# Optimization experiments

Measured on AMD Instinct MI355X. Metric: run time of the kernel, lower is better.

The kernel has to match this reference:

```python
import math
import jax, jax.numpy as jnp
from jax import lax
import numpy as np

D_MODEL = 1024
BATCH = 8
SEQ = 2048
DEPTH = 2
DEC_BATCH = 128
DEC_SEQ = 4

HEAD_DIM = 128
MIX_WIDTH = D_MODEL // 2
N_HEADS = MIX_WIDTH // HEAD_DIM
N_BRANCH = 3
CONV_W = 4
D_FF = 4 * D_MODEL
CHUNK = 64
EPS = 1e-6

_SPLIT_SIZES = [MIX_WIDTH] * 4 + [N_HEADS] * 2 \
    + [MIX_WIDTH] * 4 + [N_HEADS] * 2 \
    + [MIX_WIDTH] * 4 \
    + [D_MODEL] * N_BRANCH
IN_COLS = sum(_SPLIT_SIZES)


def rmsnorm(x, w):
    xf = x.astype(jnp.float32)
    y = xf * lax.rsqrt(jnp.mean(xf * xf, -1, keepdims=True) + EPS)
    return (y * w.astype(jnp.float32)).astype(x.dtype)


def head_rms(x):
    return x * lax.rsqrt(jnp.mean(x * x, -1, keepdims=True) + EPS)


def l2n(x):
    return x * lax.rsqrt(jnp.sum(x * x, -1, keepdims=True) + EPS)


def heads(x):
    b, t, _ = x.shape
    return x.reshape(b, t, N_HEADS, HEAD_DIM).transpose(0, 2, 1, 3)


def unheads(x):
    b, h, t, d = x.shape
    return x.transpose(0, 2, 1, 3).reshape(b, t, h * d)


def to_chunks(x, c):
    b, h, t = x.shape[:3]
    x = x.reshape(b, h, t // c, c, *x.shape[3:])
    return jnp.moveaxis(x, 2, 0)


def from_chunks(y):
    y = jnp.moveaxis(y, 0, 2)
    return y.reshape(y.shape[0], y.shape[1], -1, *y.shape[4:])


def split_cols(proj):
    idx = [int(i) for i in np.cumsum(_SPLIT_SIZES)[:-1]]
    return jnp.split(proj, idx, axis=-1)


def mlstm_scan(q, k, v, i_log, f_log, C0, n0, m0):
    t_len = q.shape[2]
    c = math.gcd(t_len, CHUNK)
    causal = jnp.tril(jnp.ones((c, c), bool))

    def step(carry, inp):
        C, n, m = carry
        qc, kc, vc, ic, fc = inp
        b = jnp.cumsum(fc, -1)
        a = b + m[..., None]
        D = b[..., :, None] - b[..., None, :] + ic[..., None, :]
        D = jnp.where(causal, D, -jnp.inf)
        mt = jnp.maximum(a, jnp.max(D, -1))
        P = jnp.einsum('bhtd,bhsd->bhts', qc, kc) * jnp.exp(D - mt[..., None])
        w_st = jnp.exp(a - mt)
        num = jnp.einsum('bhts,bhsv->bhtv', P, vc) + w_st[..., None] * jnp.einsum('bhtk,bhkv->bhtv', qc, C)
        den = jnp.sum(P, -1) + w_st * jnp.einsum('bhtk,bhk->bht', qc, n)
        h = num / jnp.maximum(jnp.abs(den), jnp.exp(-mt))[..., None]
        m_new = mt[..., -1]
        ws = jnp.exp(D[..., -1, :] - m_new[..., None])
        wc = jnp.exp(a[..., -1] - m_new)
        C_new = wc[..., None, None] * C + jnp.einsum('bhs,bhsk,bhsv->bhkv', ws, kc, vc)
        n_new = wc[..., None] * n + jnp.einsum('bhs,bhsk->bhk', ws, kc)
        return (C_new, n_new, m_new), h

    xs = tuple(to_chunks(z, c) for z in (q, k, v, i_log, f_log))
    (C, n, m), h = lax.scan(step, (C0, n0, m0), xs)
    return from_chunks(h), C, n, m


def gdn_scan(q, k, v, beta, logg, S0):
    t_len = q.shape[2]
    dv = v.shape[-1]
    c = math.gcd(t_len, CHUNK)
    incl = jnp.tril(jnp.ones((c, c), bool))
    strict = jnp.tril(jnp.ones((c, c), bool), -1)
    eye = jnp.eye(c, dtype=jnp.float32)

    def step(S, inp):
        qc, kc, vc, bc, gc = inp
        G = jnp.cumsum(gc, -1)
        decay = jnp.exp(jnp.where(incl, G[..., :, None] - G[..., None, :], -jnp.inf))
        kk = jnp.einsum('bhtd,bhsd->bhts', kc, kc)
        A = eye + jnp.where(strict, bc[..., :, None] * kk * decay, 0.0)
        rhs = jnp.concatenate([bc[..., None] * vc, (bc * jnp.exp(G))[..., None] * kc], -1)
        sol = lax.linalg.triangular_solve(A, rhs, left_side=True, lower=True, unit_diagonal=True)
        u, w = sol[..., :dv], sol[..., dv:]
        v_new = u - jnp.einsum('bhtk,bhkv->bhtv', w, S)
        qk = jnp.einsum('bhtd,bhsd->bhts', qc, kc) * decay
        o = jnp.einsum('bhtk,bhkv->bhtv', qc * jnp.exp(G)[..., None], S) \
            + jnp.einsum('bhts,bhsv->bhtv', qk, v_new)
        GL = G[..., -1]
        S_new = jnp.exp(GL)[..., None, None] * S \
            + jnp.einsum('bhsk,bhsv->bhkv', kc * jnp.exp(GL[..., None] - G)[..., None], v_new)
        return S_new, o

    xs = tuple(to_chunks(z, c) for z in (q, k, v, beta, logg))
    S, o = lax.scan(step, S0, xs)
    return from_chunks(o), S


def hgrn_scan(q, k, v, f_log, S0):
    t_len = q.shape[2]
    c = math.gcd(t_len, CHUNK)
    incl = jnp.tril(jnp.ones((c, c), bool))

    def step(S, inp):
        qc, kc, vc, fc = inp
        Bc = jnp.cumsum(fc, 2)
        diff = Bc[:, :, :, None, :] - Bc[:, :, None, :, :]
        diff = jnp.where(incl[..., None], diff, -jnp.inf)
        A = jnp.einsum('bhtk,bhsk,bhtsk->bhts', qc, kc, jnp.exp(diff))
        o = jnp.einsum('bhtk,bhkv->bhtv', qc * jnp.exp(Bc), S) + jnp.einsum('bhts,bhsv->bhtv', A, vc)
        BL = Bc[:, :, -1]
        S_new = jnp.exp(BL)[..., None] * S \
            + jnp.einsum('bhsk,bhsv->bhkv', kc * jnp.exp(BL[:, :, None] - Bc), vc)
        return S_new, o

    xs = tuple(to_chunks(z, c) for z in (q, k, v, f_log))
    S, o = lax.scan(step, S0, xs)
    return from_chunks(o), S


def mixer(xn, p, st):
    f32 = jnp.float32
    t_len = xn.shape[1]
    proj = jnp.einsum('btd,dc->btc', xn, p['w_in']).astype(f32)
    (ml_q, ml_k, ml_v, ml_o, ml_i, ml_f,
     gd_q, gd_k, gd_v, gd_z, gd_b, gd_a,
     hg_q, hg_f, hg_i, hg_g,
     gate_a, gate_b, gate_c) = split_cols(proj)
    C0, n0, m0, S0_gd, conv0, S0_hg = st

    i_log = jnp.swapaxes(ml_i + p['ml_i_bias'].astype(f32), 1, 2)
    f_log = jnp.swapaxes(jax.nn.log_sigmoid(ml_f + p['ml_f_bias'].astype(f32)), 1, 2)
    h, C1, n1, m1 = mlstm_scan(heads(ml_q), heads(ml_k) * HEAD_DIM ** -0.5, heads(ml_v),
                               i_log, f_log, C0.astype(f32), n0.astype(f32), m0.astype(f32))
    y_ml = unheads(head_rms(h)) * p['ml_norm_w'].astype(f32) * jax.nn.sigmoid(ml_o)

    qkv = jnp.concatenate([gd_q, gd_k, gd_v], -1)
    buf = jnp.concatenate([conv0.astype(f32), qkv], 1)
    cw = p['gd_conv_w'].astype(f32)
    conv = sum(buf[:, j:j + t_len] * cw[j] for j in range(CONV_W))
    conv = jax.nn.silu(conv)
    conv1 = buf[:, t_len:]
    cq, ck, cv = jnp.split(conv, 3, axis=-1)
    beta = jnp.swapaxes(jax.nn.sigmoid(gd_b), 1, 2)
    logg = jnp.swapaxes(-jnp.exp(p['gd_A_log'].astype(f32))
                        * jax.nn.softplus(gd_a + p['gd_dt_bias'].astype(f32)), 1, 2)
    o_gd, S1_gd = gdn_scan(l2n(heads(cq)) * HEAD_DIM ** -0.5, l2n(heads(ck)), heads(cv),
                           beta, logg, S0_gd.astype(f32))
    y_gd = unheads(head_rms(o_gd) * p['gd_norm_w'].astype(f32)) * jax.nn.silu(gd_z)

    lb = p['hg_lb'].astype(f32)
    g_f = lb + (1.0 - lb) * jax.nn.sigmoid(hg_f)
    k_hg = (1.0 - lb) * jax.nn.sigmoid(-hg_f)
    o_hg, S1_hg = hgrn_scan(heads(jax.nn.silu(hg_q)), heads(k_hg), heads(hg_i),
                            heads(jnp.log(g_f)), S0_hg.astype(f32))
    y_hg = rmsnorm(unheads(o_hg), p['hg_norm_w']) * jax.nn.silu(hg_g)

    ys = jnp.stack([y_ml, y_gd, y_hg], 2)
    br = jnp.einsum('btnw,nwd->btnd', ys, p['w_branch'].astype(f32))
    gates = jax.nn.sigmoid(jnp.stack([gate_a, gate_b, gate_c], 2))
    merged = jnp.sum(gates * br, 2).astype(xn.dtype)
    out = jnp.einsum('btd,de->bte', merged, p['w_out'])
    return out, (C1, n1, m1, S1_gd, conv1, S1_hg)


def run_group(x, states, params):
    new = [[] for _ in range(len(states))]
    for l in range(DEPTH):
        p = {name: arr[l] for name, arr in params.items()}
        mix, st = mixer(rmsnorm(x, p['norm1_w']), p, tuple(s[l] for s in states))
        x = x + mix
        xn = rmsnorm(x, p['norm2_w'])
        hid = jnp.square(jax.nn.relu(xn @ p['w_up']))
        x = x + hid @ p['w_down']
        for lst, s in zip(new, st):
            lst.append(s)
    return x, tuple(jnp.stack(s) for s in new)


def setup_inputs(seed: int = 0) -> dict:
    key = jax.random.key(seed)
    ks = iter(jax.random.split(key, 32))

    def nrm(shape, s):
        return jax.random.normal(next(ks), shape, jnp.float32) * s

    W, H, Dh, D = MIX_WIDTH, N_HEADS, HEAD_DIM, D_MODEL
    dt = jnp.exp(jax.random.uniform(next(ks), (DEPTH, H), jnp.float32, math.log(1e-3), math.log(1e-1)))
    inp = {}
    inp['x_prompt'] = nrm((BATCH, SEQ, D), 1.0)
    inp['x_sample'] = nrm((DEC_BATCH, DEC_SEQ, D), 1.0)
    inp['state_mlstm_C'] = nrm((DEPTH, DEC_BATCH, H, Dh, Dh), 0.3)
    inp['state_mlstm_n'] = nrm((DEPTH, DEC_BATCH, H, Dh), 0.3)
    inp['state_mlstm_m'] = nrm((DEPTH, DEC_BATCH, H), 1.0)
    inp['state_gdn_S'] = nrm((DEPTH, DEC_BATCH, H, Dh, Dh), 0.3)
    inp['state_gdn_conv'] = nrm((DEPTH, DEC_BATCH, CONV_W - 1, 3 * W), 1.0)
    inp['state_hgrn_S'] = nrm((DEPTH, DEC_BATCH, H, Dh, Dh), 0.5)
    inp['norm1_w'] = 1.0 + nrm((DEPTH, D), 0.1)
    inp['w_in'] = nrm((DEPTH, D, IN_COLS), D ** -0.5)
    inp['ml_i_bias'] = nrm((DEPTH, H), 0.1)
    inp['ml_f_bias'] = jnp.linspace(3.0, 6.0, H, dtype=jnp.float32) + nrm((DEPTH, H), 0.1)
    inp['ml_norm_w'] = 1.0 + nrm((DEPTH, W), 0.1)
    inp['gd_conv_w'] = nrm((DEPTH, CONV_W, 3 * W), 0.5)
    inp['gd_A_log'] = jnp.log(jax.random.uniform(next(ks), (DEPTH, H), jnp.float32, 1.0, 16.0))
    inp['gd_dt_bias'] = dt + jnp.log(-jnp.expm1(-dt))
    inp['gd_norm_w'] = 1.0 + nrm((DEPTH, Dh), 0.1)
    inp['hg_lb_logits'] = nrm((DEPTH, W), 0.5)
    inp['hg_norm_w'] = 1.0 + nrm((DEPTH, W), 0.1)
    inp['w_branch'] = nrm((DEPTH, N_BRANCH, W, D), W ** -0.5)
    inp['w_out'] = nrm((DEPTH, D, D), D ** -0.5)
    inp['norm2_w'] = 1.0 + nrm((DEPTH, D), 0.1)
    inp['w_up'] = nrm((DEPTH, D, D_FF), D ** -0.5)
    inp['w_down'] = nrm((DEPTH, D_FF, D), 0.5 * D_FF ** -0.5)
    inp['final_norm_w'] = 1.0 + nrm((D,), 0.1)
    return inp


def reference(x_prompt, x_sample, state_mlstm_C, state_mlstm_n, state_mlstm_m, state_gdn_S,
              state_gdn_conv, state_hgrn_S, norm1_w, w_in, ml_i_bias, ml_f_bias, ml_norm_w,
              gd_conv_w, gd_A_log, gd_dt_bias, gd_norm_w, hg_lb_logits, hg_norm_w, w_branch,
              w_out, norm2_w, w_up, w_down, final_norm_w):
    f32 = jnp.float32
    sm = jax.nn.softmax(hg_lb_logits.astype(f32), axis=0)
    hg_lb = jnp.cumsum(sm, axis=0) - sm[0:1]
    params = dict(norm1_w=norm1_w, w_in=w_in, ml_i_bias=ml_i_bias, ml_f_bias=ml_f_bias,
                  ml_norm_w=ml_norm_w, gd_conv_w=gd_conv_w, gd_A_log=gd_A_log,
                  gd_dt_bias=gd_dt_bias, gd_norm_w=gd_norm_w, hg_lb=hg_lb, hg_norm_w=hg_norm_w,
                  w_branch=w_branch, w_out=w_out, norm2_w=norm2_w, w_up=w_up, w_down=w_down)

    bp = x_prompt.shape[0]
    zero_states = (jnp.zeros((DEPTH, bp, N_HEADS, HEAD_DIM, HEAD_DIM), f32),
                   jnp.zeros((DEPTH, bp, N_HEADS, HEAD_DIM), f32),
# ... rest of the reference not shown
```

## Files before the change

### kernel.hip

```cpp
#include <hip/hip_runtime.h>
#include <hip/hip_cooperative_groups.h>
#include <cstdio>
namespace cg = cooperative_groups;

typedef unsigned short u16;
using bf16x8 = __attribute__((ext_vector_type(8))) short;
using f32x4 = __attribute__((ext_vector_type(4))) float;
typedef float v2f __attribute__((ext_vector_type(2)));

#define DEVI __device__ __forceinline__

constexpr int D = 1024;
constexpr int MP = 16384, MS = 512, M = MP + MS;
constexpr int NPROJ = 6144, NPROJ_PAD = 6272;
constexpr int INC = 9232;
constexpr int DFF = 4096;
constexpr int NTHREADS = 512;
constexpr int LDS_BYTES = 112 * 1024;
constexpr int LDX = 1088, LDH = 4160, LDY = 1600, LDW1 = 1088, LDWB = 576, LDWD = 4160;

constexpr size_t OFF_Y = 0;
constexpr size_t OFF_P_MC = (size_t)M * D;
constexpr size_t OFF_P_MN = OFF_P_MC + 2ull * 8 * 4 * 128 * 128;
constexpr size_t OFF_P_MM = OFF_P_MN + 2ull * 8 * 4 * 128;
constexpr size_t OFF_P_GS = OFF_P_MM + 2ull * 8 * 4;
constexpr size_t OFF_P_GC = OFF_P_GS + 2ull * 8 * 4 * 128 * 128;
constexpr size_t OFF_P_HS = OFF_P_GC + 2ull * 8 * 3 * 1536;
constexpr size_t OFF_S_MC = OFF_P_HS + 2ull * 8 * 4 * 128 * 128;
constexpr size_t OFF_S_MN = OFF_S_MC + 2ull * 128 * 4 * 128 * 128;
constexpr size_t OFF_S_MM = OFF_S_MN + 2ull * 128 * 4 * 128;
constexpr size_t OFF_S_GS = OFF_S_MM + 2ull * 128 * 4;
constexpr size_t OFF_S_GC = OFF_S_GS + 2ull * 128 * 4 * 128 * 128;
constexpr size_t OFF_S_HS = OFF_S_GC + 2ull * 128 * 3 * 1536;
static_assert(OFF_S_HS + 2ull * 128 * 4 * 128 * 128 == 72172608ull, "output size");

constexpr size_t WS_WT_IN = 0;
constexpr size_t WS_WT_GATE = WS_WT_IN + 2ull * NPROJ_PAD * LDW1 * 2;
constexpr size_t WS_WT_BR = WS_WT_GATE + 2ull * 3072 * LDW1 * 2;
constexpr size_t WS_WT_OUT = WS_WT_BR + 2ull * 3 * 1024 * LDWB * 2;
constexpr size_t WS_WT_UP = WS_WT_OUT + 2ull * 1024 * LDW1 * 2;
constexpr size_t WS_WT_DN = WS_WT_UP + 2ull * 4096 * LDW1 * 2;
constexpr size_t WS_PROJ = WS_WT_DN + 2ull * 1024 * LDWD * 2;
constexpr size_t WS_CONV = WS_PROJ + (size_t)M * NPROJ * 2;
constexpr size_t WS_OBUF = WS_CONV + (size_t)M * 1536 * 2;
constexpr size_t WS_XN = WS_OBUF + (size_t)M * LDY * 2;
constexpr size_t WS_SMALL = WS_XN + (size_t)M * LDX * 2;
constexpr size_t WS_GATES = WS_SMALL;
constexpr size_t WS_DM = WS_GATES + (size_t)M * 16 * 4;
constexpr size_t WS_BAR = WS_DM + (size_t)M * 8 * 4;
constexpr size_t WS_BAR_BYTES = 16384;
constexpr size_t WS_END = WS_BAR + WS_BAR_BYTES;
static_assert(WS_END <= 439571584ull, "workspace budget");
static_assert((size_t)M * LDH * 2 <= (size_t)M * NPROJ * 2 && (size_t)M * LDX * 2 <= (size_t)M * 1536 * 2, "aliases fit");

struct Params {
  const float *x_prompt, *x_sample, *st_mC, *st_mn, *st_mm, *st_gS, *st_gconv, *st_hS;
  const float *norm1_w, *w_in, *ml_i_bias, *ml_f_bias, *ml_norm_w, *gd_conv_w, *gd_A_log, *gd_dt_bias,
      *gd_norm_w, *hg_lb_logits, *hg_norm_w, *w_branch, *w_out, *norm2_w, *w_up, *w_down, *final_norm_w;
  float* out;
  unsigned char* ws;
};

DEVI u16 f2bf(float f) { unsigned u = __float_as_uint(f); return (u16)((u + 0x7fffu + ((u >> 16) & 1u)) >> 16); }
DEVI unsigned pk2(float lo, float hi) { return (unsigned)f2bf(lo) | ((unsigned)f2bf(hi) << 16); }
DEVI float bflo(unsigned u) { return __uint_as_float(u << 16); }
DEVI float bfhi(unsigned u) { return __uint_as_float(u & 0xffff0000u); }
DEVI float sigm(float x) { return 1.f / (1.f + __expf(-x)); }
DEVI float silu(float x) { return x * sigm(x); }
DEVI float softplus(float x) { return fmaxf(x, 0.f) + log1pf(__expf(-fabsf(x))); }
DEVI int otid() { int t = threadIdx.x; asm volatile("" : "+v"(t)); return t; }
DEVI float wave_sum(float v) {
#pragma unroll
  for (int o = 32; o > 0; o >>= 1) v += __shfl_xor(v, o);
  return v;
}
template <int CTRL> DEVI float dpp_f(float v) {
  return __int_as_float(__builtin_amdgcn_update_dpp(0, __float_as_int(v), CTRL, 0xf, 0xf, false));
}
DEVI float row16_sum(float v) {
  v += dpp_f<0x128>(v);
  v += dpp_f<0x124>(v);
  v += dpp_f<0x122>(v);
  v += dpp_f<0x121>(v);
  return v;
}

DEVI void tr_seg(const float* __restrict__ src, int ld, int K, int ncols, u16* __restrict__ dst, int dld, float* tile, int& off) {
  const int G = gridDim.x;
  const int ntk = K >> 6, ntn = ncols >> 6, nt = ntk * ntn;
  const int start = (int)(((long)blockIdx.x + (long)G * 4096 - off) % G);
  const int tid_ = otid(); const int c = tid_ & 63, r0 = tid_ >> 6;
  for (int t = start; t < nt; t += G) {
    const int tk = t % ntk, tn = t / ntk;
    const int k0 = tk * 64, n0 = tn * 64;
#pragma unroll
    for (int i = 0; i < 8; ++i) {
      const int r = r0 + 8 * i;
      tile[r * 65 + c] = src[(size_t)(k0 + r) * ld + n0 + c];
    }
    __syncthreads();
#pragma unroll
    for (int i = 0; i < 8; ++i) {
      const int rr = r0 + 8 * i;
      dst[(size_t)(n0 + rr) * dld + k0 + c] = f2bf(tile[c * 65 + rr]);
    }
    __syncthreads();
  }
  off += nt;
}

DEVI void phase_wprep(const Params& p, float* tile) {
  int off = 0;
  u16* wt_in = (u16*)(p.ws + WS_WT_IN);
  u16* wt_gate = (u16*)(p.ws + WS_WT_GATE);
  u16* wt_br = (u16*)(p.ws + WS_WT_BR);
  u16* wt_out = (u16*)(p.ws + WS_WT_OUT);
  u16* wt_up = (u16*)(p.ws + WS_WT_UP);
  u16* wt_dn = (u16*)(p.ws + WS_WT_DN);
  for (int l = 0; l < 2; ++l) {
    const float* win = p.w_in + (size_t)l * 1024 * INC;
    for (int s = 0; s < 12; ++s) {
      const int srccol = (s < 4) ? s * 512 : (s < 8 ? 2056 + (s - 4) * 512 : 4112 + (s - 8) * 512);
      tr_seg(win + srccol, INC, 1024, 512, wt_in + ((size_t)l * NPROJ_PAD + s * 512) * LDW1, LDW1, tile, off);
    }
    tr_seg(win + 6160, INC, 1024, 3072, wt_gate + (size_t)l * 3072 * LDW1, LDW1, tile, off);
    for (int b = 0; b < 3; ++b)
      tr_seg(p.w_branch + (size_t)(l * 3 + b) * 512 * 1024, 1024, 512, 1024, wt_br + (size_t)(l * 3 + b) * 1024 * LDWB, LDWB, tile, off);
    tr_seg(p.w_out + (size_t)l * 1024 * 1024, 1024, 1024, 1024, wt_out + (size_t)l * 1024 * LDW1, LDW1, tile, off);
    tr_seg(p.w_up + (size_t)l * 1024 * 4096, 4096, 1024, 4096, wt_up + (size_t)l * 4096 * LDW1, LDW1, tile, off);
    tr_seg(p.w_down + (size_t)l * 4096 * 1024, 1024, 4096, 1024, wt_dn + (size_t)l * 1024 * LDWD, LDWD, tile, off);
  }
  for (int idx = blockIdx.x * NTHREADS + otid(); idx < 2 * 128 * 1024; idx += gridDim.x * NTHREADS) {
    const int l = idx >> 17, rem = idx & 131071, r = rem >> 10, k = rem & 1023;
    float v = 0.f;
    if (r < 16) {
      const int sc = (r < 8) ? 2048 + r : 4104 + (r - 8);
      v = p.w_in[(size_t)l * 1024 * INC + (size_t)k * INC + sc];
    }
    wt_in[((size_t)l * NPROJ_PAD + 6144 + r) * LDW1 + k] = f2bf(v);
// ... 113 lines not shown
  __builtin_amdgcn_sched_barrier(0);
  GLOAD(q, 64);
  __builtin_amdgcn_sched_barrier(0);
  GLOAD(p, 128);
  __builtin_amdgcn_sched_barrier(0);
  __syncthreads();
#pragma unroll 1
  for (int kt = 0; kt < nk; kt += 2) {
    LOADFR(0);
    __builtin_amdgcn_sched_barrier(0);
    SSTORE(q, 1);
    const int k3 = (kt + 3 < nk) ? kt + 3 : nk - 1;
    GLOAD(q, k3 * 64);
    __builtin_amdgcn_sched_barrier(0);
    MFMAS();
    __builtin_amdgcn_sched_barrier(0);
    __syncthreads();
    LOADFR(1);
    __builtin_amdgcn_sched_barrier(0);
    SSTORE(p, 0);
    const int k4 = (kt + 4 < nk) ? kt + 4 : nk - 1;
    GLOAD(p, k4 * 64);
    __builtin_amdgcn_sched_barrier(0);
    MFMAS();
    __builtin_amdgcn_sched_barrier(0);
    __syncthreads();
  }
#undef GLOAD
#undef SSTORE
#undef LOADFR
#undef MFMAS
}

DEVI bool tile_map(int it, int MT, int NT, int& mt, int& nt) {
  const int G = gridDim.x, per = G >> 3;
  const int t = it * G + (blockIdx.x & 7) * per + (blockIdx.x >> 3);
  if (t >= MT * NT) return false;
  constexpr int GM = 4;
  const int gsize = GM * NT;
  const int g = t / gsize, tl = t - g * gsize;
  int gsz = MT - g * GM;
  if (gsz > GM) gsz = GM;
  mt = g * GM + (tl % gsz);
  nt = tl / gsz;
  return true;
}

template <int WMT, int WNT>
DEVI void zero_acc(f32x4 (&acc)[WMT][WNT]) {
#pragma unroll
  for (int i = 0; i < WMT; ++i)
#pragma unroll
    for (int j = 0; j < WNT; ++j) acc[i][j] = f32x4{0.f, 0.f, 0.f, 0.f};
}

DEVI void phase_proj(const Params& p, int l, u16* smem) {
  const u16* xn = (const u16*)(p.ws + WS_XN);
  const u16* wt = (const u16*)(p.ws + WS_WT_IN) + (size_t)l * NPROJ_PAD * LDW1;
  u16* proj = (u16*)(p.ws + WS_PROJ);
  float* small = (float*)(p.ws + WS_SMALL);
  const int tid_ = otid(); const int lane = tid_ & 63, w = tid_ >> 6, wm = w >> 1, wn = w & 1, fr = lane & 15, fq = lane >> 4;
  constexpr int NT = NPROJ_PAD / 128, MT = M / 256;
  for (int it = 0; it * (int)gridDim.x < MT * NT; ++it) {
    int mt, nt;
    if (!tile_map(it, MT, NT, mt, nt)) break;
    const int m0 = mt * 256, n0 = nt * 128;
    f32x4 acc[4][4];
    zero_acc(acc);
    gemm_core<4, 4>(xn + (size_t)m0 * LDX, LDX, wt + (size_t)n0 * LDW1, LDW1, 1024, acc, smem);
#pragma unroll
    for (int i = 0; i < 4; ++i)
#pragma unroll
      for (int j = 0; j < 4; ++j) {
        const int m = m0 + wm * 64 + i * 16 + fr, n = n0 + wn * 64 + j * 16 + fq * 4;
        if (n < NPROJ) {
          uint2 o;
          o.x = pk2(acc[i][j][0], acc[i][j][1]);
          o.y = pk2(acc[i][j][2], acc[i][j][3]);
          *(uint2*)(proj + (size_t)m * NPROJ + n) = o;
        } else if (n < NPROJ + 16) {
          *(float4*)(small + (size_t)m * 16 + (n - NPROJ)) = float4{acc[i][j][0], acc[i][j][1], acc[i][j][2], acc[i][j][3]};
        }
      }
  }
}

DEVI void phase_up(const Params& p, int l, u16* smem) {
  const u16* xn = (const u16*)(p.ws + WS_XN);
  const u16* wt = (const u16*)(p.ws + WS_WT_UP) + (size_t)l * 4096 * LDW1;
  u16* hid = (u16*)(p.ws + WS_PROJ);
  const int tid_ = otid(); const int lane = tid_ & 63, w = tid_ >> 6, wm = w >> 1, wn = w & 1, fr = lane & 15, fq = lane >> 4;
  constexpr int NT = DFF / 128, MT = M / 256;
  for (int it = 0; it * (int)gridDim.x < MT * NT; ++it) {
    int mt, nt;
    if (!tile_map(it, MT, NT, mt, nt)) break;
    const int m0 = mt * 256, n0 = nt * 128;
    f32x4 acc[4][4];
    zero_acc(acc);
    gemm_core<4, 4>(xn + (size_t)m0 * LDX, LDX, wt + (size_t)n0 * LDW1, LDW1, 1024, acc, smem);
#pragma unroll
    for (int i = 0; i < 4; ++i)
#pragma unroll
      for (int j = 0; j < 4; ++j) {
        const int m = m0 + wm * 64 + i * 16 + fr, n = n0 + wn * 64 + j * 16 + fq * 4;
        float r0 = fmaxf(acc[i][j][0], 0.f), r1 = fmaxf(acc[i][j][1], 0.f), r2 = fmaxf(acc[i][j][2], 0.f), r3 = fmaxf(acc[i][j][3], 0.f);
        uint2 o;
        o.x = pk2(r0 * r0, r1 * r1);
        o.y = pk2(r2 * r2, r3 * r3);
        *(uint2*)(hid + (size_t)m * LDH + n) = o;
      }
  }
}

DEVI void phase_merge(const Params& p, int l, u16* smem) {
  const u16* xn = (const u16*)(p.ws + WS_XN);
  const u16* y = (const u16*)(p.ws + WS_OBUF);
  const u16* wg = (const u16*)(p.ws + WS_WT_GATE) + (size_t)l * 3072 * LDW1;
  const u16* wb = (const u16*)(p.ws + WS_WT_BR) + (size_t)l * 3 * 1024 * LDWB;
  u16* merged = (u16*)(p.ws + WS_CONV);
  const int tid_ = otid(); const int lane = tid_ & 63, w = tid_ >> 6, wm = w >> 1, wn = w & 1, fr = lane & 15, fq = lane >> 4;
  constexpr int NT = D / 128, MT = M / 128;
  for (int it = 0; it * (int)gridDim.x < MT * NT; ++it) {
    int mt, nt;
    if (!tile_map(it, MT, NT, mt, nt)) break;
    const int m0 = mt * 128, n0 = nt * 128;
    f32x4 accM[2][4];
    zero_acc(accM);
#pragma unroll 1
    for (int b = 0; b < 3; ++b) {
      f32x4 accG[2][4], accB[2][4];
      zero_acc(accG);
      zero_acc(accB);
      gemm_core<2, 4>(xn + (size_t)m0 * LDX, LDX, wg + ((size_t)b * 1024 + n0) * LDW1, LDW1, 1024, accG, smem);
      gemm_core<2, 4>(y + (size_t)m0 * LDY + b * 512, LDY, wb + ((size_t)b * 1024 + n0) * LDWB, LDWB, 512, accB, smem);
#pragma unroll
      for (int i = 0; i < 2; ++i)
#pragma unroll
        for (int j = 0; j < 4; ++j)
#pragma unroll
          for (int r = 0; r < 4; ++r) accM[i][j][r] += sigm(accG[i][j][r]) * accB[i][j][r];
    }
#pragma unroll
    for (int i = 0; i < 2; ++i)
#pragma unroll
      for (int j = 0; j < 4; ++j) {
        const int m = m0 + wm * 32 + i * 16 + fr, n = n0 + wn * 64 + j * 16 + fq * 4;
        uint2 o;
        o.x = pk2(accM[i][j][0], accM[i][j][1]);
        o.y = pk2(accM[i][j][2], accM[i][j][3]);
        *(uint2*)(merged + (size_t)m * LDX + n) = o;
      }
  }
}

DEVI void phase_resid(const u16* A, int lda, int K, const u16* wt, int ldb, const float* xin_p, const float* xin_s, float* xout, u16* smem) {
  const int tid_ = otid(); const int lane = tid_ & 63, w = tid_ >> 6, wm = w >> 1, wn = w & 1, fr = lane & 15, fq = lane >> 4;
  constexpr int NT = D / 128, MT = M / 128;
  for (int it = 0; it * (int)gridDim.x < MT * NT; ++it) {
    int mt, nt;
    if (!tile_map(it, MT, NT, mt, nt)) break;
    const int m0 = mt * 128, n0 = nt * 128;
    f32x4 acc[2][4];
    zero_acc(acc);
    gemm_core<2, 4>(A + (size_t)m0 * lda, lda, wt + (size_t)n0 * ldb, ldb, K, acc, smem);
#pragma unroll
    for (int i = 0; i < 2; ++i)
#pragma unroll
      for (int j = 0; j < 4; ++j) {
        const int m = m0 + wm * 32 + i * 16 + fr, n = n0 + wn * 64 + j * 16 + fq * 4;
        const float* xr = (m < MP) ? xin_p + (size_t)m * D : xin_s + (size_t)(m - MP) * D;
        const float4 xv = *(const float4*)(xr + n);
        float4 o;
        o.x = xv.x + acc[i][j][0]; o.y = xv.y + acc[i][j][1]; o.z = xv.z + acc[i][j][2]; o.w = xv.w + acc[i][j][3];
        *(float4*)(xout + (size_t)m * D + n) = o;
      }
  }
}

DEVI void phase_prep(const Params& p, int l) {
  const int tid_ = otid(); const int lane = tid_ & 63, gw = blockIdx.x * 8 + (tid_ >> 6), nw = gridDim.x * 8;
  u16* proj = (u16*)(p.ws + WS_PROJ);
  u16* conv = (u16*)(p.ws + WS_CONV);
  const float* small = (const float*)(p.ws + WS_SMALL);
  float* gates = (float*)(p.ws + WS_GATES);
  constexpr int NTASK = (M / 4) * 21;
  for (int task = gw; task < NTASK; task += nw) {
    const int tg = task / 21, k = task - tg * 21;
    const int m0 = tg * 4;
    const bool samp = m0 >= MP;
    int b, t0;
    if (!samp) { b = m0 >> 11; t0 = m0 & 2047; } else { b = (m0 - MP) >> 2; t0 = 0; }
    if (k < 12) {
      const int pp = k >> 2, hh = k & 3;
// ... 173 lines not shown
        const float mt = bs + fmaxf(mstart, R);
        float mprev = __shfl_up(mt, 1);
        if (lane == 0) mprev = mstart;
        const float fw = __expf(g1 + mprev - mt);
        const float iw = __expf(g0 - mt) * 0.08838834764831845f;
        if (lane < 32) {
          float* gd = gl + (buf * 32 + lane) * 4;
          gd[0] = fw; gd[1] = iw; gd[2] = mt;
        }
        int lastv = T - j * 32 - 1;
        if (lastv > 31) lastv = 31;
        mstart = __shfl(mt, lastv);
      }
    } else if (KIND == 1) {
      if (tid < 32) {
        float* gd = gl + (buf * 32 + tid) * 4;
        gd[0] = g0; gd[1] = g1;
      }
    }
  };

  const bool do_n = (KIND == 0) && (colbase == 0) && (w == 0);
  const int nblk = (T + 31) >> 5;
  prefetch(0);
  stage(0, 0);
  __syncthreads();
  for (int j = 0; j < nblk; ++j) {
    const int buf = j & 1;
    if (j + 1 < nblk) prefetch(j + 1);
    int steps = T - j * 32;
    if (steps > 32) steps = 32;
    u16* const obase = obuf + (size_t)(rowbase + j * 32) * LDY + ocol + h * 128 + col0;
    float* const dmbase = dm + (size_t)(rowbase + j * 32) * 8 + h;
#pragma unroll 4
    for (int t = 0; t < steps; ++t) {
      const float* qp = qk + (buf * 32 + t) * 256 + kg * 8;
      const float4 qa = *(const float4*)(qp), qb = *(const float4*)(qp + 4);
      const float4 ka = *(const float4*)(qp + 128), kb = *(const float4*)(qp + 132);
      const v2f q2[4] = {v2f{qa.x, qa.y}, v2f{qa.z, qa.w}, v2f{qb.x, qb.y}, v2f{qb.z, qb.w}};
      const v2f k2[4] = {v2f{ka.x, ka.y}, v2f{ka.z, ka.w}, v2f{kb.x, kb.y}, v2f{kb.z, kb.w}};
      const float* vp = vl + (buf * 32 + t) * 64 + wc;
      const float* gp = gl + (buf * 32 + t) * 4;
      if (KIND == 0) {
        const float fw = gp[0], iw = gp[1];
        const v2f fw2 = v2f{fw, fw};
        const float2 vv = *(const float2*)vp;
        const float va[2] = {vv.x * iw, vv.y * iw};
        float num[2];
#pragma unroll
        for (int c = 0; c < 2; ++c) {
          const v2f vc2 = v2f{va[c], va[c]};
          v2f a = v2f{0.f, 0.f};
#pragma unroll
          for (int i = 0; i < 4; ++i) {
            S[c][i] = fw2 * S[c][i] + k2[i] * vc2;
            a += q2[i] * S[c][i];
          }
          num[c] = row16_sum(a.x + a.y);
        }
        if (kg == 0) *(unsigned*)(obase + t * LDY) = pk2(num[0], num[1]);
        if (do_n) {
          const v2f iw2 = v2f{iw, iw};
          v2f a = v2f{0.f, 0.f};
#pragma unroll
          for (int i = 0; i < 4; ++i) {
            nv[i] = fw2 * nv[i] + k2[i] * iw2;
            a += q2[i] * nv[i];
          }
          const float den = row16_sum(a.x + a.y);
          if (lane == 0) { dmbase[t * 8] = den; dmbase[t * 8 + 4] = gp[2]; }
        }
      } else if (KIND == 1) {
        const float beta = gp[0], g = gp[1];
        const float v = vp[0];
        v2f a = v2f{0.f, 0.f};
#pragma unroll
        for (int i = 0; i < 4; ++i) a += k2[i] * S[0][i];
        const float kS = row16_sum(a.x + a.y);
        const float vn = beta * (v - g * kS);
        const v2f g2 = v2f{g, g}, vn2 = v2f{vn, vn};
        v2f o2 = v2f{0.f, 0.f};
#pragma unroll
        for (int i = 0; i < 4; ++i) {
          S[0][i] = g2 * S[0][i] + k2[i] * vn2;
          o2 += q2[i] * S[0][i];
        }
        const float o = row16_sum(o2.x + o2.y);
        if (kg == 0) obase[t * LDY] = f2bf(o);
      } else {
        const float2 vv = *(const float2*)vp;
        const float va[2] = {vv.x, vv.y};
        float num[2];
#pragma unroll
        for (int c = 0; c < 2; ++c) {
          const v2f vc2 = v2f{va[c], va[c]};
          v2f a = v2f{0.f, 0.f};
#pragma unroll
          for (int i = 0; i < 4; ++i) {
            S[c][i] = S[c][i] + k2[i] * (vc2 - S[c][i]);
            a += q2[i] * S[c][i];
          }
          num[c] = row16_sum(a.x + a.y);
        }
        if (kg == 0) *(unsigned*)(obase + t * LDY) = pk2(num[0], num[1]);
      }
    }
    if (j + 1 < nblk) stage(j + 1, buf ^ 1);
    __syncthreads();
  }
#pragma unroll
  for (int c = 0; c < CPL; ++c)
#pragma unroll
    for (int i = 0; i < 4; ++i) {
      Sout[(size_t)(kg * 8 + 2 * i) * 128 + col0 + c] = S[c][i].x;
      Sout[(size_t)(kg * 8 + 2 * i + 1) * 128 + col0 + c] = S[c][i].y;
    }
  if (KIND == 0 && colbase == 0 && w == 0) {
    if (cl == 0) {
      float* no = p.out + (samp ? OFF_S_MN : OFF_P_MN) + ((size_t)(l * NB + b) * 4 + h) * 128 + kg * 8;
#pragma unroll
      for (int i = 0; i < 4; ++i) { no[2 * i] = nv[i].x; no[2 * i + 1] = nv[i].y; }
    }
    if (lane == 0) p.out[(samp ? OFF_S_MM : OFF_P_MM) + (size_t)(l * NB + b) * 4 + h] = mstart;
  }
  __syncthreads();
}

DEVI void phase_scan(const Params& p, int l, float* smem) {
  constexpr int NU = 256 + 4096;
  for (int u = blockIdx.x; u < NU; u += gridDim.x) {
    if (u < 128) {
      const int seq = u >> 2;
      scan_unit<1>(p, l, false, seq >> 2, seq & 3, (u & 3) * 32, smem);
    } else if (u < 192) {
      const int uu = u - 128, seq = uu >> 1;
      scan_unit<0>(p, l, false, seq >> 2, seq & 3, (uu & 1) * 64, smem);
    } else if (u < 256) {
// ... 127 lines not shown
        const unsigned old = xb_add(&bar[XB_XSUB(b.x)], 1u);
        const unsigned gen = old / nloc;
        if (old + 1u == (gen + 1u) * nloc) {
            __builtin_amdgcn_fence(__ATOMIC_RELEASE, "agent");
            asm volatile("s_waitcnt vmcnt(0)" ::: "memory");
            const unsigned og = xb_add(&bar[XB_TOP], 1u);
            const unsigned tg = og / nx;
            if (og + 1u == (tg + 1u) * nx) xb_add(&bar[XB_TOPGEN], 1u);
            else XB_SPIN(xb_ld(&bar[XB_TOPGEN]) == tg, bar);
            __builtin_amdgcn_fence(__ATOMIC_ACQUIRE, "agent");
            xb_add(&bar[XB_XGEN(b.x)], 1u);
            asm volatile("s_waitcnt vmcnt(0)" ::: "memory");
        } else {
            XB_SPIN(xb_ld(&bar[XB_XGEN(b.x)]) == gen, bar);
            __builtin_amdgcn_fence(__ATOMIC_ACQUIRE, "agent");
            asm volatile("s_waitcnt vmcnt(0)" ::: "memory");
        }
    }
    __syncthreads();
}


__global__ void __launch_bounds__(NTHREADS) mega_fwd(Params p) {
  extern __shared__ __attribute__((aligned(16))) unsigned char smem_raw[];
  cg::grid_group grid = cg::this_grid();
  float* smf = (float*)smem_raw;
  u16* smh = (u16*)smem_raw;
  u16* xn = (u16*)(p.ws + WS_XN);
  float* x = p.out;

  volatile LAS unsigned* bst = (volatile LAS unsigned*)(smem_raw + LDS_BYTES - 16);
  if (threadIdx.x < 2) bst[threadIdx.x] = 0u;
  __syncthreads();
  const XcdBarrier xbar = xcd_barrier_post((unsigned*)(p.ws + WS_BAR), bst);
  phase_wprep(p, smf);
  phase_norm(p.x_prompt, p.x_sample, p.norm1_w, xn);
  grid.sync();
#pragma unroll 1
  for (int l = 0; l < 2; ++l) {
    phase_proj(p, l, smh);
    xcd_barrier(xbar);
    phase_prep(p, l);
    xcd_barrier(xbar);
    phase_scan(p, l, smf);
    xcd_barrier(xbar);
    phase_post(p, l);
    xcd_barrier(xbar);
    phase_merge(p, l, smh);
    xcd_barrier(xbar);
    if (l == 0)
      phase_resid((const u16*)(p.ws + WS_CONV), LDX, 1024, (const u16*)(p.ws + WS_WT_OUT), LDW1, p.x_prompt, p.x_sample, x, smh);
    else
      phase_resid((const u16*)(p.ws + WS_CONV), LDX, 1024, (const u16*)(p.ws + WS_WT_OUT) + (size_t)1024 * LDW1, LDW1, x, x + (size_t)MP * D, x, smh);
    xcd_barrier(xbar);
    phase_norm(x, x + (size_t)MP * D, p.norm2_w + l * D, xn);
    xcd_barrier(xbar);
    phase_up(p, l, smh);
    xcd_barrier(xbar);
    phase_resid((const u16*)(p.ws + WS_PROJ), LDH, 4096, (const u16*)(p.ws + WS_WT_DN) + (size_t)l * 1024 * LDWD, LDWD, x, x + (size_t)MP * D, x, smh);
    xcd_barrier(xbar);
    if (l == 0) {
      phase_norm(x, x + (size_t)MP * D, p.norm1_w + D, xn);
      xcd_barrier(xbar);
    }
  }
  phase_final_norm(x, p.final_norm_w);
}

extern "C" void kernel_launch(void* const* d_in, const int* in_sizes, int n_in, void* d_out, int out_size, void* d_ws,
                              size_t ws_size, hipStream_t stream) {
  static int grid_blocks = 0;
  if (!grid_blocks) {
    int dev = 0, cus = 0, per_cu = 0;
    hipGetDevice(&dev);
    hipDeviceGetAttribute(&cus, hipDeviceAttributeMultiprocessorCount, dev);
    hipFuncSetAttribute((const void*)mega_fwd, hipFuncAttributeMaxDynamicSharedMemorySize, LDS_BYTES);
    hipOccupancyMaxActiveBlocksPerMultiprocessor(&per_cu, (const void*)mega_fwd, NTHREADS, LDS_BYTES);
    if (per_cu < 1) { fprintf(stderr, "occupancy query returned %d\n", per_cu); per_cu = 1; }
    grid_blocks = cus;
    if (ws_size < WS_END) fprintf(stderr, "workspace too small: %zu < %zu\n", ws_size, (size_t)WS_END);
  }
  Params p{};
  p.x_prompt = (const float*)d_in[0]; p.x_sample = (const float*)d_in[1];
  p.st_mC = (const float*)d_in[2]; p.st_mn = (const float*)d_in[3]; p.st_mm = (const float*)d_in[4];
  p.st_gS = (const float*)d_in[5]; p.st_gconv = (const float*)d_in[6]; p.st_hS = (const float*)d_in[7];
  p.norm1_w = (const float*)d_in[8]; p.w_in = (const float*)d_in[9]; p.ml_i_bias = (const float*)d_in[10];
  p.ml_f_bias = (const float*)d_in[11]; p.ml_norm_w = (const float*)d_in[12]; p.gd_conv_w = (const float*)d_in[13];
  p.gd_A_log = (const float*)d_in[14]; p.gd_dt_bias = (const float*)d_in[15]; p.gd_norm_w = (const float*)d_in[16];
  p.hg_lb_logits = (const float*)d_in[17]; p.hg_norm_w = (const float*)d_in[18]; p.w_branch = (const float*)d_in[19];
  p.w_out = (const float*)d_in[20]; p.norm2_w = (const float*)d_in[21]; p.w_up = (const float*)d_in[22];
  p.w_down = (const float*)d_in[23]; p.final_norm_w = (const float*)d_in[24];
  p.out = (float*)d_out;
// ... 7 lines not shown
```

Baseline: 4.395 ms.

## Use 256x256 GEMM tiles, XCD-aware tile mapping, batched scan output writes, faster weight prep

The input projection and up-projection GEMMs move from 256x128 tiles to a new 256x256 double-buffered core, which needs more LDS and raises per-tile reuse. Tile assignment now uses a virtual CU index derived from each block's actual XCC id, so neighbouring tiles share an XCD's L2. The scan loop holds results in registers and lets one lane per 16-step group write them, replacing a store from lane group 0 on every step. Weight transposition drops the LDS round trip and is done per wave with vector stores, and the row reduction is written as inline DPP asm. The bigger tiles raise register and LDS pressure and leave fewer tiles to spread across blocks.

Measured after the change: 4.164 ms. 1.06x faster.

```diff
diff --git a/kernel.hip b/kernel.hip
--- a/kernel.hip
+++ b/kernel.hip
@@ -16,7 +16,7 @@
 constexpr int INC = 9232;
 constexpr int DFF = 4096;
 constexpr int NTHREADS = 512;
-constexpr int LDS_BYTES = 112 * 1024;
+constexpr int LDS_BYTES = 132 * 1024;
 constexpr int LDX = 1088, LDH = 4160, LDY = 1600, LDW1 = 1088, LDWB = 576, LDWD = 4160;
 
 constexpr size_t OFF_Y = 0;
@@ -78,33 +78,31 @@
   return __int_as_float(__builtin_amdgcn_update_dpp(0, __float_as_int(v), CTRL, 0xf, 0xf, false));
 }
 DEVI float row16_sum(float v) {
-  v += dpp_f<0x128>(v);
-  v += dpp_f<0x124>(v);
-  v += dpp_f<0x122>(v);
-  v += dpp_f<0x121>(v);
+  float r;
+  asm("s_nop 1\n\tv_add_f32_dpp %0, %1, %1 row_ror:8 row_mask:0xf bank_mask:0xf" : "=v"(r) : "v"(v));
+  asm("s_nop 1\n\tv_add_f32_dpp %0, %1, %1 row_ror:4 row_mask:0xf bank_mask:0xf" : "=v"(v) : "v"(r));
+  asm("s_nop 1\n\tv_add_f32_dpp %0, %1, %1 row_ror:2 row_mask:0xf bank_mask:0xf" : "=v"(r) : "v"(v));
+  asm("s_nop 1\n\tv_add_f32_dpp %0, %1, %1 row_ror:1 row_mask:0xf bank_mask:0xf" : "=v"(v) : "v"(r));
   return v;
 }
 
 DEVI void tr_seg(const float* __restrict__ src, int ld, int K, int ncols, u16* __restrict__ dst, int dld, float* tile, int& off) {
-  const int G = gridDim.x;
-  const int ntk = K >> 6, ntn = ncols >> 6, nt = ntk * ntn;
-  const int start = (int)(((long)blockIdx.x + (long)G * 4096 - off) % G);
-  const int tid_ = otid(); const int c = tid_ & 63, r0 = tid_ >> 6;
-  for (int t = start; t < nt; t += G) {
-    const int tk = t % ntk, tn = t / ntk;
-    const int k0 = tk * 64, n0 = tn * 64;
-#pragma unroll
-    for (int i = 0; i < 8; ++i) {
-      const int r = r0 + 8 * i;
-      tile[r * 65 + c] = src[(size_t)(k0 + r) * ld + n0 + c];
-    }
-    __syncthreads();
-#pragma unroll
-    for (int i = 0; i < 8; ++i) {
-      const int rr = r0 + 8 * i;
-      dst[(size_t)(n0 + rr) * dld + k0 + c] = f2bf(tile[c * 65 + rr]);
-    }
-    __syncthreads();
+  const int tid_ = otid();
+  const int lane = tid_ & 63, gw = blockIdx.x * 8 + (tid_ >> 6), nw = gridDim.x * 8;
+  const int nkb = K >> 4, nnb = ncols >> 6, nt = nkb * nnb;
+  const int start = (int)(((long)gw + (long)nw * 4096 - off) % nw);
+  for (int t = start; t < nt; t += nw) {
+    const int kb = t % nkb, nb = t / nkb;
+    const float* sp = src + (size_t)(kb * 16) * ld + nb * 64 + lane;
+    float v[16];
+#pragma unroll
+    for (int i = 0; i < 16; ++i) v[i] = sp[(size_t)i * ld];
+    uint4 o0, o1;
+    o0.x = pk2(v[0], v[1]); o0.y = pk2(v[2], v[3]); o0.z = pk2(v[4], v[5]); o0.w = pk2(v[6], v[7]);
+    o1.x = pk2(v[8], v[9]); o1.y = pk2(v[10], v[11]); o1.z = pk2(v[12], v[13]); o1.w = pk2(v[14], v[15]);
+    u16* dp = dst + (size_t)(nb * 64 + lane) * dld + kb * 16;
+    *(uint4*)dp = o0;
+    *(uint4*)(dp + 8) = o1;
   }
   off += nt;
 }
@@ -284,9 +282,9 @@
 #undef MFMAS
 }
 
-DEVI bool tile_map(int it, int MT, int NT, int& mt, int& nt) {
-  const int G = gridDim.x, per = G >> 3;
-  const int t = it * G + (blockIdx.x & 7) * per + (blockIdx.x >> 3);
+DEVI bool tile_map(int it, int vcu, int MT, int NT, int& mt, int& nt) {
+  const int G = gridDim.x;
+  const int t = it * G + vcu;
   if (t >= MT * NT) return false;
   constexpr int GM = 4;
   const int gsize = GM * NT;
@@ -306,25 +304,112 @@
     for (int j = 0; j < WNT; ++j) acc[i][j] = f32x4{0.f, 0.f, 0.f, 0.f};
 }
 
-DEVI void phase_proj(const Params& p, int l, u16* smem) {
+
+DEVI void gemm_core_big(const u16* __restrict__ A, int lda, const u16* __restrict__ B, int ldb, int K,
+                        f32x4 (&acc)[4][8], u16* smem) {
+  u16* sA = smem;
+  u16* sB = smem + 2 * 256 * LDS_S;
+  const int tid = otid(), lane = tid & 63, w = tid >> 6, wm = w >> 1, wn = w & 1;
+  const int fr = lane & 15, fq = lane >> 4;
+  const int crow = tid >> 3, ckc = tid & 7;
+  const int wsw = (ckc ^ (crow & 7)) * 8;
+  const int rsw0 = (fq ^ (fr & 7)) * 8;
+  uint4 pa0, pa1, pa2, pa3, pb0, pb1, pb2, pb3;
+  const u16* Ag = A + (size_t)crow * lda + ckc * 8;
+  const u16* Bg = B + (size_t)crow * ldb + ckc * 8;
+  const int nk = K >> 6;
+#define BGLOAD(KO)                                                                    \
+  do {                                                                                \
+    pa0 = *(const uint4*)(Ag + (KO));                                                 \
+    pa1 = *(const uint4*)(Ag + (size_t)64 * lda + (KO));                              \
+    pa2 = *(const uint4*)(Ag + (size_t)128 * lda + (KO));                             \
+    pa3 = *(const uint4*)(Ag + (size_t)192 * lda + (KO));                             \
+    pb0 = *(const uint4*)(Bg + (KO));                                                 \
+    pb1 = *(const uint4*)(Bg + (size_t)64 * ldb + (KO));                              \
+    pb2 = *(const uint4*)(Bg + (size_t)128 * ldb + (KO));                             \
+    pb3 = *(const uint4*)(Bg + (size_t)192 * ldb + (KO));                             \
+  } while (0)
+#define BSSTORE(NB)                                                                   \
+  do {                                                                                \
+    u16* dA = sA + ((NB) * 256 + crow) * LDS_S + wsw;                                 \
+    u16* dB = sB + ((NB) * 256 + crow) * LDS_S + wsw;                                 \
+    *(uint4*)(dA) = pa0;                                                              \
+    *(uint4*)(dA + 64 * LDS_S) = pa1;                                                 \
+    *(uint4*)(dA + 128 * LDS_S) = pa2;                                                \
+    *(uint4*)(dA + 192 * LDS_S) = pa3;                                                \
+    *(uint4*)(dB) = pb0;                                                              \
+    *(uint4*)(dB + 64 * LDS_S) = pb1;                                                 \
+    *(uint4*)(dB + 128 * LDS_S) = pb2;                                                \
+    *(uint4*)(dB + 192 * LDS_S) = pb3;                                                \
+  } while (0)
+#define BLOADFR(BUF, KS)                                                              \
+  do {                                                                                \
+    const u16* cA = sA + ((BUF) * 256 + wm * 64 + fr) * LDS_S + (rsw0 ^ ((KS) * 32)); \
+    const u16* cB = sB + ((BUF) * 256 + wn * 128 + fr) * LDS_S + (rsw0 ^ ((KS) * 32)); \
+    _Pragma("unroll") for (int i = 0; i < 4; ++i) af[i] = *(const bf16x8*)(cA + i * 16 * LDS_S);  \
+    _Pragma("unroll") for (int j = 0; j < 8; ++j) bfr[j] = *(const bf16x8*)(cB + j * 16 * LDS_S); \
+  } while (0)
+#define BMFMAS()                                                                      \
+  do {                                                                                \
+    _Pragma("unroll") for (int i = 0; i < 4; ++i)                                     \
+      _Pragma("unroll") for (int j = 0; j < 8; ++j)                                   \
+        acc[i][j] = __builtin_amdgcn_mfma_f32_16x16x32_bf16(bfr[j], af[i], acc[i][j], 0, 0, 0);  \
+  } while (0)
+#define BHALF(BUF, KNEXT)                                                             \
+  do {                                                                                \
+    BLOADFR(BUF, 0);                                                                  \
+    __builtin_amdgcn_sched_barrier(0);                                                \
+    BSSTORE((BUF) ^ 1);                                                               \
+    BGLOAD((KNEXT) * 64);                                                             \
+    __builtin_amdgcn_sched_barrier(0);                                                \
+    BMFMAS();                                                                         \
+    __builtin_amdgcn_sched_barrier(0);                                                \
+    BLOADFR(BUF, 1);                                                                  \
+    __builtin_amdgcn_sched_barrier(0);                                                \
+    BMFMAS();                                                                         \
+    __builtin_amdgcn_sched_barrier(0);                                                \
+    __syncthreads();                                                                  \
+  } while (0)
+  bf16x8 af[4], bfr[8];
+  BGLOAD(0);
+  BSSTORE(0);
+  __builtin_amdgcn_sched_barrier(0);
+  BGLOAD(64);
+  __builtin_amdgcn_sched_barrier(0);
+  __syncthreads();
+#pragma unroll 1
+  for (int kt = 0; kt < nk; kt += 2) {
+    const int k2 = (kt + 2 < nk) ? kt + 2 : nk - 1;
+    BHALF(0, k2);
+    const int k3 = (kt + 3 < nk) ? kt + 3 : nk - 1;
+    BHALF(1, k3);
+  }
+#undef BGLOAD
+#undef BSSTORE
+#undef BLOADFR
+#undef BMFMAS
+#undef BHALF
+}
+
+DEVI void phase_proj(const Params& p, int l, int vcu, u16* smem) {
   const u16* xn = (const u16*)(p.ws + WS_XN);
   const u16* wt = (const u16*)(p.ws + WS_WT_IN) + (size_t)l * NPROJ_PAD * LDW1;
   u16* proj = (u16*)(p.ws + WS_PROJ);
   float* small = (float*)(p.ws + WS_SMALL);
   const int tid_ = otid(); const int lane = tid_ & 63, w = tid_ >> 6, wm = w >> 1, wn = w & 1, fr = lane & 15, fq = lane >> 4;
-  constexpr int NT = NPROJ_PAD / 128, MT = M / 256;
+  constexpr int NT = 25, MT = M / 256;
   for (int it = 0; it * (int)gridDim.x < MT * NT; ++it) {
     int mt, nt;
-    if (!tile_map(it, MT, NT, mt, nt)) break;
-    const int m0 = mt * 256, n0 = nt * 128;
-    f32x4 acc[4][4];
+    if (!tile_map(it, vcu, MT, NT, mt, nt)) break;
+    const int m0 = mt * 256, n0 = nt * 256;
+    f32x4 acc[4][8];
     zero_acc(acc);
-    gemm_core<4, 4>(xn + (size_t)m0 * LDX, LDX, wt + (size_t)n0 * LDW1, LDW1, 1024, acc, smem);
+    gemm_core_big(xn + (size_t)m0 * LDX, LDX, wt + (size_t)n0 * LDW1, LDW1, 1024, acc, smem);
 #pragma unroll
     for (int i = 0; i < 4; ++i)
 #pragma unroll
-      for (int j = 0; j < 4; ++j) {
-        const int m = m0 + wm * 64 + i * 16 + fr, n = n0 + wn * 64 + j * 16 + fq * 4;
+      for (int j = 0; j < 8; ++j) {
+        const int m = m0 + wm * 64 + i * 16 + fr, n = n0 + wn * 128 + j * 16 + fq * 4;
         if (n < NPROJ) {
           uint2 o;
           o.x = pk2(acc[i][j][0], acc[i][j][1]);
@@ -337,24 +422,24 @@
   }
 }
 
-DEVI void phase_up(const Params& p, int l, u16* smem) {
+DEVI void phase_up(const Params& p, int l, int vcu, u16* smem) {
   const u16* xn = (const u16*)(p.ws + WS_XN);
   const u16* wt = (const u16*)(p.ws + WS_WT_UP) + (size_t)l * 4096 * LDW1;
   u16* hid = (u16*)(p.ws + WS_PROJ);
   const int tid_ = otid(); const int lane = tid_ & 63, w = tid_ >> 6, wm = w >> 1, wn = w & 1, fr = lane & 15, fq = lane >> 4;
-  constexpr int NT = DFF / 128, MT = M / 256;
+  constexpr int NT = DFF / 256, MT = M / 256;
   for (int it = 0; it * (int)gridDim.x < MT * NT; ++it) {
     int mt, nt;
-    if (!tile_map(it, MT, NT, mt, nt)) break;
-    const int m0 = mt * 256, n0 = nt * 128;
-    f32x4 acc[4][4];
+    if (!tile_map(it, vcu, MT, NT, mt, nt)) break;
+    const int m0 = mt * 256, n0 = nt * 256;
+    f32x4 acc[4][8];
     zero_acc(acc);
-    gemm_core<4, 4>(xn + (size_t)m0 * LDX, LDX, wt + (size_t)n0 * LDW1, LDW1, 1024, acc, smem);
+    gemm_core_big(xn + (size_t)m0 * LDX, LDX, wt + (size_t)n0 * LDW1, LDW1, 1024, acc, smem);
 #pragma unroll
     for (int i = 0; i < 4; ++i)
 #pragma unroll
-      for (int j = 0; j < 4; ++j) {
-        const int m = m0 + wm * 64 + i * 16 + fr, n = n0 + wn * 64 + j * 16 + fq * 4;
+      for (int j = 0; j < 8; ++j) {
+        const int m = m0 + wm * 64 + i * 16 + fr, n = n0 + wn * 128 + j * 16 + fq * 4;
         float r0 = fmaxf(acc[i][j][0], 0.f), r1 = fmaxf(acc[i][j][1], 0.f), r2 = fmaxf(acc[i][j][2], 0.f), r3 = fmaxf(acc[i][j][3], 0.f);
         uint2 o;
         o.x = pk2(r0 * r0, r1 * r1);
@@ -364,7 +449,7 @@
   }
 }
 
-DEVI void phase_merge(const Params& p, int l, u16* smem) {
+DEVI void phase_merge(const Params& p, int l, int vcu, u16* smem) {
   const u16* xn = (const u16*)(p.ws + WS_XN);
   const u16* y = (const u16*)(p.ws + WS_OBUF);
   const u16* wg = (const u16*)(p.ws + WS_WT_GATE) + (size_t)l * 3072 * LDW1;
@@ -374,7 +459,7 @@
   constexpr int NT = D / 128, MT = M / 128;
   for (int it = 0; it * (int)gridDim.x < MT * NT; ++it) {
     int mt, nt;
-    if (!tile_map(it, MT, NT, mt, nt)) break;
+    if (!tile_map(it, vcu, MT, NT, mt, nt)) break;
     const int m0 = mt * 128, n0 = nt * 128;
     f32x4 accM[2][4];
     zero_acc(accM);
@@ -405,12 +490,12 @@
   }
 }
 
-DEVI void phase_resid(const u16* A, int lda, int K, const u16* wt, int ldb, const float* xin_p, const float* xin_s, float* xout, u16* smem) {
+DEVI void phase_resid(const u16* A, int lda, int K, const u16* wt, int ldb, const float* xin_p, const float* xin_s, float* xout, int vcu, u16* smem) {
   const int tid_ = otid(); const int lane = tid_ & 63, w = tid_ >> 6, wm = w >> 1, wn = w & 1, fr = lane & 15, fq = lane >> 4;
   constexpr int NT = D / 128, MT = M / 128;
   for (int it = 0; it * (int)gridDim.x < MT * NT; ++it) {
     int mt, nt;
-    if (!tile_map(it, MT, NT, mt, nt)) break;
+    if (!tile_map(it, vcu, MT, NT, mt, nt)) break;
     const int m0 = mt * 128, n0 = nt * 128;
     f32x4 acc[2][4];
     zero_acc(acc);
@@ -650,77 +735,92 @@
     if (steps > 32) steps = 32;
     u16* const obase = obuf + (size_t)(rowbase + j * 32) * LDY + ocol + h * 128 + col0;
     float* const dmbase = dm + (size_t)(rowbase + j * 32) * 8 + h;
+    for (int t0 = 0; t0 < steps; t0 += 16) {
+      int ns = steps - t0;
+      if (ns > 16) ns = 16;
+      float keep0 = 0.f, keep1 = 0.f, keepd = 0.f, keepm = 0.f;
 #pragma unroll 4
-    for (int t = 0; t < steps; ++t) {
-      const float* qp = qk + (buf * 32 + t) * 256 + kg * 8;
-      const float4 qa = *(const float4*)(qp), qb = *(const float4*)(qp + 4);
-      const float4 ka = *(const float4*)(qp + 128), kb = *(const float4*)(qp + 132);
-      const v2f q2[4] = {v2f{qa.x, qa.y}, v2f{qa.z, qa.w}, v2f{qb.x, qb.y}, v2f{qb.z, qb.w}};
-      const v2f k2[4] = {v2f{ka.x, ka.y}, v2f{ka.z, ka.w}, v2f{kb.x, kb.y}, v2f{kb.z, kb.w}};
-      const float* vp = vl + (buf * 32 + t) * 64 + wc;
-      const float* gp = gl + (buf * 32 + t) * 4;
-      if (KIND == 0) {
-        const float fw = gp[0], iw = gp[1];
-        const v2f fw2 = v2f{fw, fw};
-        const float2 vv = *(const float2*)vp;
-        const float va[2] = {vv.x * iw, vv.y * iw};
-        float num[2];
-#pragma unroll
-        for (int c = 0; c < 2; ++c) {
-          const v2f vc2 = v2f{va[c], va[c]};
+      for (int tt = 0; tt < ns; ++tt) {
+        const int t = t0 + tt;
+        const float* qp = qk + (buf * 32 + t) * 256 + kg * 8;
+        const float4 qa = *(const float4*)(qp), qb = *(const float4*)(qp + 4);
+        const float4 ka = *(const float4*)(qp + 128), kb = *(const float4*)(qp + 132);
+        const v2f q2[4] = {v2f{qa.x, qa.y}, v2f{qa.z, qa.w}, v2f{qb.x, qb.y}, v2f{qb.z, qb.w}};
+        const v2f k2[4] = {v2f{ka.x, ka.y}, v2f{ka.z, ka.w}, v2f{kb.x, kb.y}, v2f{kb.z, kb.w}};
+        const float* vp = vl + (buf * 32 + t) * 64 + wc;
+        const float* gp = gl + (buf * 32 + t) * 4;
+        const bool mine = (kg == tt);
+        if (KIND == 0) {
+          const float fw = gp[0], iw = gp[1];
+          const v2f fw2 = v2f{fw, fw};
+          const float2 vv = *(const float2*)vp;
+          const float va[2] = {vv.x * iw, vv.y * iw};
+          float num[2];
+#pragma unroll
+          for (int c = 0; c < 2; ++c) {
+            const v2f vc2 = v2f{va[c], va[c]};
+            v2f a = v2f{0.f, 0.f};
+#pragma unroll
+            for (int i = 0; i < 4; ++i) {
+              S[c][i] = fw2 * S[c][i] + k2[i] * vc2;
+              a += q2[i] * S[c][i];
+            }
+            num[c] = row16_sum(a.x + a.y);
+          }
+          keep0 = mine ? num[0] : keep0;
+          keep1 = mine ? num[1] : keep1;
+          if (do_n) {
+            const v2f iw2 = v2f{iw, iw};
+            v2f a = v2f{0.f, 0.f};
+#pragma unroll
+            for (int i = 0; i < 4; ++i) {
+              nv[i] = fw2 * nv[i] + k2[i] * iw2;
+              a += q2[i] * nv[i];
+            }
+            const float den = row16_sum(a.x + a.y);
+            keepd = mine ? den : keepd;
+            keepm = mine ? gp[2] : keepm;
+          }
+        } else if (KIND == 1) {
+          const float beta = gp[0], g = gp[1];
+          const float v = vp[0];
           v2f a = v2f{0.f, 0.f};
 #pragma unroll
+          for (int i = 0; i < 4; ++i) a += k2[i] * S[0][i];
+          const float kS = row16_sum(a.x + a.y);
+          const float vn = beta * (v - g * kS);
+          const v2f g2 = v2f{g, g}, vn2 = v2f{vn, vn};
+          v2f o2 = v2f{0.f, 0.f};
+#pragma unroll
           for (int i = 0; i < 4; ++i) {
-            S[c][i] = fw2 * S[c][i] + k2[i] * vc2;
-            a += q2[i] * S[c][i];
+            S[0][i] = g2 * S[0][i] + k2[i] * vn2;
+            o2 += q2[i] * S[0][i];
           }
-          num[c] = row16_sum(a.x + a.y);
+          const float o = row16_sum(o2.x + o2.y);
+          keep0 = mine ? o : keep0;
+        } else {
+          const float2 vv = *(const float2*)vp;
+          const float va[2] = {vv.x, vv.y};
+          float num[2];
+#pragma unroll
+          for (int c = 0; c < 2; ++c) {
+            const v2f vc2 = v2f{va[c], va[c]};
+            v2f a = v2f{0.f, 0.f};
+#pragma unroll
+            for (int i = 0; i < 4; ++i) {
+              S[c][i] = S[c][i] + k2[i] * (vc2 - S[c][i]);
+              a += q2[i] * S[c][i];
+            }
+            num[c] = row16_sum(a.x + a.y);
+          }
+          keep0 = mine ? num[0] : keep0;
+          keep1 = mine ? num[1] : keep1;
         }
-        if (kg == 0) *(unsigned*)(obase + t * LDY) = pk2(num[0], num[1]);
-        if (do_n) {
-          const v2f iw2 = v2f{iw, iw};
-          v2f a = v2f{0.f, 0.f};
-#pragma unroll
-          for (int i = 0; i < 4; ++i) {
-            nv[i] = fw2 * nv[i] + k2[i] * iw2;
-            a += q2[i] * nv[i];
-          }
-          const float den = row16_sum(a.x + a.y);
-          if (lane == 0) { dmbase[t * 8] = den; dmbase[t * 8 + 4] = gp[2]; }
-        }
-      } else if (KIND == 1) {
-        const float beta = gp[0], g = gp[1];
-        const float v = vp[0];
-        v2f a = v2f{0.f, 0.f};
-#pragma unroll
-        for (int i = 0; i < 4; ++i) a += k2[i] * S[0][i];
-        const float kS = row16_sum(a.x + a.y);
-        const float vn = beta * (v - g * kS);
-        const v2f g2 = v2f{g, g}, vn2 = v2f{vn, vn};
-        v2f o2 = v2f{0.f, 0.f};
-#pragma unroll
-        for (int i = 0; i < 4; ++i) {
-          S[0][i] = g2 * S[0][i] + k2[i] * vn2;
-          o2 += q2[i] * S[0][i];
-        }
-        const float o = row16_sum(o2.x + o2.y);
-        if (kg == 0) obase[t * LDY] = f2bf(o);
-      } else {
-        const float2 vv = *(const float2*)vp;
-        const float va[2] = {vv.x, vv.y};
-        float num[2];
-#pragma unroll
-        for (int c = 0; c < 2; ++c) {
-          const v2f vc2 = v2f{va[c], va[c]};
-          v2f a = v2f{0.f, 0.f};
-#pragma unroll
-          for (int i = 0; i < 4; ++i) {
-            S[c][i] = S[c][i] + k2[i] * (vc2 - S[c][i]);
-            a += q2[i] * S[c][i];
-          }
-          num[c] = row16_sum(a.x + a.y);
-        }
-        if (kg == 0) *(unsigned*)(obase + t * LDY) = pk2(num[0], num[1]);
+      }
+      if (kg < ns) {
+        if (KIND == 1) obase[(size_t)(t0 + kg) * LDY] = f2bf(keep0);
+        else *(unsigned*)(obase + (size_t)(t0 + kg) * LDY) = pk2(keep0, keep1);
+        if (do_n && cl == 0) { dmbase[(t0 + kg) * 8] = keepd; dmbase[(t0 + kg) * 8 + 4] = keepm; }
       }
     }
     if (j + 1 < nblk) stage(j + 1, buf ^ 1);
@@ -914,13 +1014,23 @@
   volatile LAS unsigned* bst = (volatile LAS unsigned*)(smem_raw + LDS_BYTES - 16);
   if (threadIdx.x < 2) bst[threadIdx.x] = 0u;
   __syncthreads();
-  const XcdBarrier xbar = xcd_barrier_post((unsigned*)(p.ws + WS_BAR), bst);
+  XcdBarrier xbar; xbar.bar = (unsigned*)(p.ws + WS_BAR); xbar.x = xb_xcc_id(); xbar.st = bst;
+  if (threadIdx.x == 0) bst[2] = xb_add(&xbar.bar[XB_XCNT(xbar.x)], 1u);
   phase_wprep(p, smf);
   phase_norm(p.x_prompt, p.x_sample, p.norm1_w, xn);
   grid.sync();
+  if (threadIdx.x == 0) {
+    const unsigned per = gridDim.x >> 3;
+    bool ok = (gridDim.x & 7u) == 0u && xbar.x < 8u;
+    for (unsigned j = 0; j < 8; ++j) ok = ok && (xb_ld(&xbar.bar[XB_XCNT(j)]) == per);
+    const unsigned rank = bst[2];
+    bst[3] = (ok && rank < per) ? xbar.x * per + rank : (blockIdx.x & 7u) * per + (blockIdx.x >> 3);
+  }
+  __syncthreads();
+  const int vcu = (int)bst[3];
 #pragma unroll 1
   for (int l = 0; l < 2; ++l) {
-    phase_proj(p, l, smh);
+    phase_proj(p, l, vcu, smh);
     xcd_barrier(xbar);
     phase_prep(p, l);
     xcd_barrier(xbar);
@@ -928,18 +1038,18 @@
     xcd_barrier(xbar);
     phase_post(p, l);
     xcd_barrier(xbar);
-    phase_merge(p, l, smh);
+    phase_merge(p, l, vcu, smh);
     xcd_barrier(xbar);
     if (l == 0)
-      phase_resid((const u16*)(p.ws + WS_CONV), LDX, 1024, (const u16*)(p.ws + WS_WT_OUT), LDW1, p.x_prompt, p.x_sample, x, smh);
+      phase_resid((const u16*)(p.ws + WS_CONV), LDX, 1024, (const u16*)(p.ws + WS_WT_OUT), LDW1, p.x_prompt, p.x_sample, x, vcu, smh);
     else
-      phase_resid((const u16*)(p.ws + WS_CONV), LDX, 1024, (const u16*)(p.ws + WS_WT_OUT) + (size_t)1024 * LDW1, LDW1, x, x + (size_t)MP * D, x, smh);
+      phase_resid((const u16*)(p.ws + WS_CONV), LDX, 1024, (const u16*)(p.ws + WS_WT_OUT) + (size_t)1024 * LDW1, LDW1, x, x + (size_t)MP * D, x, vcu, smh);
     xcd_barrier(xbar);
     phase_norm(x, x + (size_t)MP * D, p.norm2_w + l * D, xn);
     xcd_barrier(xbar);
-    phase_up(p, l, smh);
+    phase_up(p, l, vcu, smh);
     xcd_barrier(xbar);
-    phase_resid((const u16*)(p.ws + WS_PROJ), LDH, 4096, (const u16*)(p.ws + WS_WT_DN) + (size_t)l * 1024 * LDWD, LDWD, x, x + (size_t)MP * D, x, smh);
+    phase_resid((const u16*)(p.ws + WS_PROJ), LDH, 4096, (const u16*)(p.ws + WS_WT_DN) + (size_t)l * 1024 * LDWD, LDWD, x, x + (size_t)MP * D, x, vcu, smh);
     xcd_barrier(xbar);
     if (l == 0) {
       phase_norm(x, x + (size_t)MP * D, p.norm1_w + D, xn);
```
